# Kernel optimization log

Measured on AMD Instinct MI355X. Metric: run time of the kernel, lower is better.

## Reference

```python
import math, functools
import jax, jax.numpy as jnp
from jax import lax
import numpy as np

D_MODEL = 1024
BATCH = 1
SEQ = 16384
DEPTH = 1
DEC_BATCH = 32
DEC_SEQ = 1
PAST_LEN = 16384
PAGE_SIZE = 128

HEAD_DIM = 64
N_NSA_HEADS = 8
N_KV = 2
N_RET_HEADS = 8
RET_DK = 64
RET_DV = 64
D_NSA = N_NSA_HEADS * HEAD_DIM
D_RET = N_RET_HEADS * RET_DV
D_MIX = D_NSA + D_RET
CMP_BLOCK = 32
CMP_STRIDE = 16
CMP_HID = 128
SLC_BLOCK = 64
N_SEL = 16
WINDOW = 512
Q_BLOCK = 128
RET_CHUNK = 128
N_BUCKETS = 32
REL_MAX_DIST = 1024
D_FF = 2816
CONV_W = 3
RMS_EPS = 1e-6
GN_EPS = 1e-5
ROPE_BASE = 10000.0
NEG_INF = -1e30
FORCE_SCORE = 1e4
SPLITS = (D_NSA, 2 * N_KV * HEAD_DIM, 2 * N_KV * HEAD_DIM, 2 * N_KV * HEAD_DIM, 3 * N_NSA_HEADS, N_RET_HEADS * RET_DK, N_RET_HEADS * RET_DK, D_RET, D_RET)
D_IN = D_NSA + 6 * N_KV * HEAD_DIM + 3 * N_NSA_HEADS + 2 * N_RET_HEADS * RET_DK + 2 * D_RET


def rmsnorm(x, g):
    xf = x.astype(jnp.float32)
    y = xf * lax.rsqrt(jnp.mean(xf * xf, axis=-1, keepdims=True) + RMS_EPS)
    return (y * g).astype(x.dtype)


def adaln(c, w, b):
    mod = jax.nn.silu(c) @ w + b
    return [m[:, None, :] for m in jnp.split(mod, 6, axis=-1)]


def rel_bucket(dist):
    n = jnp.maximum(dist, 0)
    max_exact = N_BUCKETS // 2
    nf = jnp.maximum(n, 1).astype(jnp.float32)
    large = max_exact + (jnp.log(nf / max_exact) / math.log(REL_MAX_DIST / max_exact) * (N_BUCKETS - max_exact)).astype(jnp.int32)
    return jnp.where(n < max_exact, n, jnp.minimum(large, N_BUCKETS - 1))


def head_bias(dist, table):
    tq, n = dist.shape
    b = jnp.take(table, rel_bucket(dist), axis=0)
    return b.reshape(tq, n, N_KV, N_NSA_HEADS // N_KV).transpose(2, 3, 0, 1)


def masked_softmax(s, mask):
    s = jnp.where(mask, s.astype(jnp.float32), NEG_INF)
    return jax.nn.softmax(s, axis=-1) * mask


def rope(x, pos):
    half = x.shape[-1] // 2
    inv = ROPE_BASE ** (-jnp.arange(half, dtype=jnp.float32) / half)
    ang = pos.astype(jnp.float32)[:, None] * inv[None, :]
    cos, sin = jnp.cos(ang)[None, :, None, :], jnp.sin(ang)[None, :, None, :]
    x1, x2 = x[..., :half].astype(jnp.float32), x[..., half:].astype(jnp.float32)
    return jnp.concatenate([x1 * cos - x2 * sin, x1 * sin + x2 * cos], axis=-1).astype(x.dtype)


def split_projection(hn, w_in):
    B, T = hn.shape[:2]
    cuts = [int(v) for v in np.cumsum(SPLITS)[:-1]]
    q_a, kv_c, kv_s, kv_w, gt, q_r, k_r, v_r, g_r = jnp.split(hn @ w_in, cuts, axis=-1)
    kvs = lambda a: a.reshape(B, T, 2, N_KV, HEAD_DIM)
    gates = jax.nn.sigmoid(gt.astype(jnp.float32)).reshape(B, T, 3, N_NSA_HEADS).astype(hn.dtype)
    return (q_a.reshape(B, T, N_NSA_HEADS, HEAD_DIM), kvs(kv_c), kvs(kv_s), kvs(kv_w), gates,
            q_r.reshape(B, T, N_RET_HEADS, RET_DK), k_r.reshape(B, T, N_RET_HEADS, RET_DK),
            v_r.reshape(B, T, N_RET_HEADS, RET_DV), g_r)


def compress(k, pe, w1, w2):
    B, L, G, dh = k.shape
    kc = k.reshape(B, L // CMP_STRIDE, CMP_STRIDE, G, dh)
    lo = jnp.einsum('bnlgd,ldh->bngh', kc, w1[:CMP_STRIDE])
    hi = jnp.einsum('bnlgd,ldh->bngh', kc, w1[CMP_STRIDE:])
    pe_term = jnp.einsum('ld,ldh->h', pe, w1)
    hid = jax.nn.gelu(lo[:, :-1] + hi[:, 1:] + pe_term)
    return jnp.einsum('bngh,he->bnge', hid, w2)


def cmp_to_slc(imp, ns):
    nc = imp.shape[-1]
    r = SLC_BLOCK // CMP_STRIDE
    pad = [(0, 0)] * (imp.ndim - 1) + [(1, r * ns - nc)]
    pp = jnp.pad(imp, pad)
    return pp[..., :r * ns].reshape(*imp.shape[:-1], ns, r).sum(-1) + pp[..., r::r]


def nsa_attend(q, t_pos, kcmp, vcmp, ks_blk, vs_blk, kw, vw, w_pos, gates, table):
    B, Tq = q.shape[:2]
    G, R = N_KV, N_NSA_HEADS // N_KV
    qg = q.reshape(B, Tq, G, R, HEAD_DIM) * (HEAD_DIM ** -0.5)
    nc = kcmp.shape[1]
    c_end = CMP_STRIDE * jnp.arange(nc) + (CMP_BLOCK - 1)
    d_c = t_pos[:, None] - c_end[None, :]
    s_c = jnp.einsum('btgrd,bngd->bgrtn', qg, kcmp) + head_bias(d_c, table)
    p_c = masked_softmax(s_c, d_c >= 0)
    o_c = jnp.einsum('bgrtn,bngd->btgrd', p_c.astype(vcmp.dtype), vcmp)
    ns = ks_blk.shape[1]
    n_sel = min(N_SEL, ns)
    imp = cmp_to_slc(p_c.sum(axis=2), ns)
    blk = jnp.arange(ns)
    cur = t_pos // SLC_BLOCK
    valid = blk[None, :] * SLC_BLOCK <= t_pos[:, None]
    forced = (blk[None, :] == 0) | (blk[None, :] == cur[:, None]) | (blk[None, :] == cur[:, None] - 1)
    score = jnp.where(valid, jnp.where(forced, FORCE_SCORE, imp), NEG_INF)
    _, idx = lax.top_k(score, n_sel)
    b_i = jnp.arange(B)[:, None, None, None]
    g_i = jnp.arange(G)[None, :, None, None]
    k_sel = ks_blk[b_i, idx, :, g_i]
    v_sel = vs_blk[b_i, idx, :, g_i]
    s_pos = idx[..., None] * SLC_BLOCK + jnp.arange(SLC_BLOCK)
    d_s = t_pos[None, None, :, None, None] - s_pos
    bias_s = jnp.moveaxis(table.reshape(N_BUCKETS, G, R)[rel_bucket(d_s), g_i[..., None]], -1, 2)
    s_s = jnp.einsum('btgrd,bgtkld->bgrtkl', qg, k_sel) + bias_s
    p_s = masked_softmax(s_s.reshape(B, G, R, Tq, -1), (d_s >= 0).reshape(B, G, 1, Tq, -1)).reshape(s_s.shape)
    o_s = jnp.einsum('bgrtkl,bgtkld->btgrd', p_s.astype(v_sel.dtype), v_sel)
    d_w = t_pos[:, None] - w_pos[None, :]
    s_w = jnp.einsum('btgrd,bsgd->bgrts', qg, kw) + head_bias(d_w, table)
    p_w = masked_softmax(s_w, (d_w >= 0) & (d_w <= WINDOW) & (w_pos >= 0)[None, :])
    o_w = jnp.einsum('bgrts,bsgd->btgrd', p_w.astype(vw.dtype), vw)
    g = gates.reshape(B, Tq, 3, G, R, 1)
    o = g[:, :, 0] * o_c + g[:, :, 1] * o_s + g[:, :, 2] * o_w
    return o.reshape(B, Tq, D_NSA)


def nsa_prompt(q_a, kv_c, kv_s, kv_w, gates, lp, table):
    B, S = q_a.shape[:2]
    kcmp = compress(kv_c[:, :, 0], lp['cmp_pe_k'], lp['w_cmp1_k'], lp['w_cmp2_k'])
    vcmp = compress(kv_c[:, :, 1], lp['cmp_pe_v'], lp['w_cmp1_v'], lp['w_cmp2_v'])
    ks_blk = kv_s[:, :, 0].reshape(B, S // SLC_BLOCK, SLC_BLOCK, N_KV, HEAD_DIM)
    vs_blk = kv_s[:, :, 1].reshape(B, S // SLC_BLOCK, SLC_BLOCK, N_KV, HEAD_DIM)
    kw_pad = jnp.pad(kv_w, ((0, 0), (WINDOW, 0), (0, 0), (0, 0), (0, 0)))

    def one_block(i):
        start = i * Q_BLOCK
        qb = lax.dynamic_slice_in_dim(q_a, start, Q_BLOCK, axis=1)
        gb = lax.dynamic_slice_in_dim(gates, start, Q_BLOCK, axis=1)
        kwb = lax.dynamic_slice_in_dim(kw_pad, start, Q_BLOCK + WINDOW, axis=1)
        t_pos = start + jnp.arange(Q_BLOCK)
        w_pos = start - WINDOW + jnp.arange(Q_BLOCK + WINDOW)
        return nsa_attend(qb, t_pos, kcmp, vcmp, ks_blk, vs_blk, kwb[:, :, 0], kwb[:, :, 1], w_pos, gb, table)

    o = lax.map(one_block, jnp.arange(S // Q_BLOCK))
    return jnp.moveaxis(o, 0, 1).reshape(B, S, D_NSA), kv_w[:, -WINDOW:]


def nsa_sample(q_a, kv_c, kv_s, kv_w, gates, lp, table, cache_c, cache_s, win_buf, page_table):
    B, T = q_a.shape[:2]
    P = page_table.shape[1] * PAGE_SIZE
    L = P + T
    Lp = -(-L // SLC_BLOCK) * SLC_BLOCK
    t_pos = P + jnp.arange(T)

    def full_rows(cache, new):
        past = cache[page_table].reshape(B, P, 2, N_KV, HEAD_DIM)
        rows = jnp.concatenate([past, new.astype(past.dtype)], axis=1)
        return jnp.pad(rows, ((0, 0), (0, Lp - L), (0, 0), (0, 0), (0, 0)))

    c_rows = full_rows(cache_c, kv_c)
    s_rows = full_rows(cache_s, kv_s)
    kcmp = compress(c_rows[:, :, 0], lp['cmp_pe_k'], lp['w_cmp1_k'], lp['w_cmp2_k'])
    vcmp = compress(c_rows[:, :, 1], lp['cmp_pe_v'], lp['w_cmp1_v'], lp['w_cmp2_v'])
    ks_blk = s_rows[:, :, 0].reshape(B, Lp // SLC_BLOCK, SLC_BLOCK, N_KV, HEAD_DIM)
    vs_blk = s_rows[:, :, 1].reshape(B, Lp // SLC_BLOCK, SLC_BLOCK, N_KV, HEAD_DIM)
    win = jnp.concatenate([win_buf.astype(kv_w.dtype), kv_w], axis=1)
    w_pos = P - win_buf.shape[1] + jnp.arange(win.shape[1])
    o = nsa_attend(q_a, t_pos, kcmp, vcmp, ks_blk, vs_blk, win[:, :, 0], win[:, :, 1], w_pos, gates, table)
    return o, win[:, -WINDOW:]


def retention_scan(q, k, v, s0, chunk):
    B, T, H, dk = q.shape
    dv = v.shape[-1]
    n_ch = T // chunk
    log_g = jnp.log1p(-jnp.exp2(-5.0 - jnp.arange(H, dtype=jnp.float32)))
    n = jnp.arange(chunk, dtype=jnp.float32)
    diff = n[:, None] - n[None, :]
    decay_in = jnp.where(diff >= 0, jnp.exp(jnp.maximum(diff, 0.0)[None] * log_g[:, None, None]), 0.0)
    decay_q = jnp.exp((n[None, :] + 1.0) * log_g[:, None]).T[None, :, :, None]
    decay_k = jnp.exp((chunk - 1.0 - n)[None, :] * log_g[:, None]).T[None, :, :, None]
    decay_c = jnp.exp(chunk * log_g)[None, :, None, None]

    def to_chunks(a):
        return jnp.moveaxis(a.astype(jnp.float32).reshape(B, n_ch, chunk, H, a.shape[-1]), 1, 0)

    def step(s, inp):
        qc, kc, vc = inp
        att = jnp.einsum('bnhd,bmhd->bhnm', qc, kc) * decay_in
        o = jnp.einsum('bhnm,bmhe->bnhe', att, vc) + jnp.einsum('bnhd,bhde->bnhe', qc, s) * decay_q
        s = s * decay_c + jnp.einsum('bmhd,bmhe->bhde', kc * decay_k, vc)
        return s, o

    s, o = lax.scan(step, s0.astype(jnp.float32), (to_chunks(q), to_chunks(k), to_chunks(v)))
# ... rest of the reference not shown
```

## Files before the change

kernel.hip:

```cpp
#include <hip/hip_runtime.h>
#include <cstdio>
#include <cstdint>

#ifndef DBG_SKIP_MIX
#define DBG_SKIP_MIX 0
#endif
#ifndef DBG_NO_NSA
#define DBG_NO_NSA 0
#endif
#ifndef PROBE_DUP
#define PROBE_DUP -1
#endif
#ifndef MK_ONE_LAUNCH
#define MK_ONE_LAUNCH 1
#endif

#define LAS __attribute__((address_space(3)))
typedef unsigned short bf16_t;
typedef short bf16x8 __attribute__((ext_vector_type(8)));
typedef float f32x4 __attribute__((ext_vector_type(4)));
typedef float f32x2 __attribute__((ext_vector_type(2)));
typedef float f32x16 __attribute__((ext_vector_type(16)));
typedef unsigned u32x4 __attribute__((ext_vector_type(4)));
typedef unsigned u32x2 __attribute__((ext_vector_type(2)));
// ... 300 lines not shown
        f(e >> 5, n0 + (e & 31), s); }
    __syncthreads();
}

__device__ __forceinline__ int map_win(int n) { return n < 1280 ? n : (n < 3328 ? n + 24 : (n < 3352 ? n - 2048 : -1)); }
struct TrDesc { const float* src; bf16_t* dst; int ldsrc, K, n0, k0, mode; };
__device__ __forceinline__ void tr_load(const TrDesc& d, float (&v)[8]) {
    const int tid = threadIdx.x, nn = tid & 63, kk0 = tid >> 6; const int n = d.n0 + nn; const int sc = (d.mode == 1) ? map_win(n) : n;
#pragma unroll
    for (int i = 0; i < 8; ++i) { const int kk = kk0 + 8 * i; v[i] = (sc >= 0) ? d.src[(size_t)(d.k0 + kk) * d.ldsrc + sc] : 0.f; }
}
__device__ __forceinline__ void tr_store(float* t, const TrDesc& d, const float (&v)[8]) {
    const int tid = threadIdx.x, nn = tid & 63, kk0 = tid >> 6;
#pragma unroll
    for (int i = 0; i < 8; ++i) t[nn * 65 + kk0 + 8 * i] = v[i];
    __syncthreads();
    const int r = tid >> 3, ks = (tid & 7) * 8; const float* row = t + r * 65 + ks;
    u32x4 w; w.x = cvt_pk_bf16(row[0], row[1]); w.y = cvt_pk_bf16(row[2], row[3]); w.z = cvt_pk_bf16(row[4], row[5]); w.w = cvt_pk_bf16(row[6], row[7]);
    *(u32x4*)(d.dst + (size_t)(d.n0 + r) * d.K + d.k0 + ks) = w;
    __syncthreads();
}
__device__ __forceinline__ void tr_unit(float* t, const float* src, int ldsrc, bf16_t* dst, int K, int n0, int k0, int mode) {
    const int tid = threadIdx.x, nn = tid & 63, kk0 = tid >> 6;
    const int n = n0 + nn; const int sc = (mode == 1) ? map_win(n) : n;
#pragma unroll
    for (int i = 0; i < 8; ++i) { const int kk = kk0 + 8 * i; t[nn * 65 + kk] = (sc >= 0) ? src[(size_t)(k0 + kk) * ldsrc + sc] : 0.f; }
    __syncthreads();
    const int r = tid >> 3, ks = (tid & 7) * 8; const float* row = t + r * 65 + ks;
    u32x4 w; w.x = cvt_pk_bf16(row[0], row[1]); w.y = cvt_pk_bf16(row[2], row[3]); w.z = cvt_pk_bf16(row[4], row[5]); w.w = cvt_pk_bf16(row[6], row[7]);
    *(u32x4*)(dst + (size_t)(n0 + r) * K + k0 + ks) = w;
    __syncthreads();
}

__device__ __forceinline__ void phase0(const Params& p, unsigned char* lds) {
    const int tid = threadIdx.x, G = gridDim.x, bid = blockIdx.x;
    unsigned char* ws = p.ws;
    bf16_t* WinT = (bf16_t*)(ws + WS_WIN_T); bf16_t* WoutT = (bf16_t*)(ws + WS_WOUT_T); bf16_t* WupT = (bf16_t*)(ws + WS_WUP_T); bf16_t* WdnT = (bf16_t*)(ws + WS_WDN_T);
    bf16_t* W1T = (bf16_t*)(ws + WS_W1T); bf16_t* W2T = (bf16_t*)(ws + WS_W2T);
    float* t = (float*)lds;
    constexpr int U_ADA = 96, U_WIN = 16 * 56, U_WOUT = 16 * 16, U_WUP = 16 * 88, U_WDN = 44 * 16, U_W1 = 2 * 32 * 2, U_W2 = 2 * 2, U_PE = 16;
    constexpr int B_ADA = 0, B_WIN = B_ADA + U_ADA, B_WOUT = B_WIN + U_WIN, B_WUP = B_WOUT + U_WOUT, B_WDN = B_WUP + U_WUP, B_W1 = B_WDN + U_WDN, B_W2 = B_W1 + U_W1, B_PE = B_W2 + U_W2, B_END = B_PE + U_PE;
    {
        auto desc = [&](int u) -> TrDesc { TrDesc d;
            if (u < B_WOUT) { const int v = u - B_WIN; d = TrDesc{p.w_in, WinT, 3352, 1024, (v % 56) * 64, (v / 56) * 64, 1}; }
            else if (u < B_WUP) { const int v = u - B_WOUT; d = TrDesc{p.w_out, WoutT, 1024, 1024, (v % 16) * 64, (v / 16) * 64, 0}; }
            else if (u < B_WDN) { const int v = u - B_WUP; d = TrDesc{p.w_up, WupT, 5632, 1024, (v % 88) * 64, (v / 88) * 64, 0}; }
            else if (u < B_W1) { const int v = u - B_WDN; d = TrDesc{p.w_down, WdnT, 1024, 2816, (v % 16) * 64, (v / 16) * 64, 0}; }
            else if (u < B_W2) { const int v = u - B_W1; const int kv = v >> 6, w = v & 63; d = TrDesc{kv ? p.w1_v : p.w1_k, W1T + (size_t)kv * 128 * 2048, 128, 2048, (w & 1) * 64, (w >> 1) * 64, 0}; }
            else { const int v = u - B_W2; const int kv = v >> 1, w = v & 1; d = TrDesc{kv ? p.w2_v : p.w2_k, W2T + (size_t)kv * 64 * 128, 64, 128, 0, w * 64, 0}; }
            return d; };
        int u = B_WIN + bid; float cur[8], nxt[8];
        if (u < B_PE) { TrDesc dc = desc(u); tr_load(dc, cur);
            for (;;) { const int un = u + G; const bool more = un < B_PE; TrDesc dn = dc; if (more) { dn = desc(un); tr_load(dn, nxt); }
                tr_store(t, dc, cur);
                if (!more) break;
#pragma unroll
                for (int i = 0; i < 8; ++i) cur[i] = nxt[i];
                dc = dn; u = un; } }
    }
    for (int u = bid; u < B_END; u += G) {
        if (u >= B_WIN && u < B_PE) continue;
        if (u < B_WIN) {
            const int ks = u / 12, cc = u % 12; float* st = t;
            for (int i = tid; i < 33 * 128; i += 512) { const int row = i >> 7, k = i & 127; const float c = (row == 0) ? p.c_p[ks * 128 + k] : p.c_s[(size_t)(row - 1) * 1024 + ks * 128 + k]; st[i] = c / (1.0f + __expf(-c)); }
            __syncthreads();
            const int col = cc * 512 + tid; float acc[33];
#pragma unroll
            for (int r = 0; r < 33; ++r) acc[r] = 0.f;
            const float* wp = p.w_ada + (size_t)(ks * 128) * 6144 + col;
            for (int k0 = 0; k0 < 128; k0 += 8) { float wv[8];
#pragma unroll
                for (int u8 = 0; u8 < 8; ++u8) wv[u8] = wp[(size_t)(k0 + u8) * 6144];
                __builtin_amdgcn_sched_barrier(0);
#pragma unroll
                for (int u8 = 0; u8 < 8; ++u8)
#pragma unroll
                    for (int r = 0; r < 33; ++r) acc[r] += st[r * 128 + k0 + u8] * wv[u8]; }
            float* mp = (float*)(ws + WS_MODP) + (size_t)ks * 33 * 6144 + col;
#pragma unroll
            for (int r = 0; r < 33; ++r) mp[(size_t)r * 6144] = acc[r];
            __syncthreads();
        } else if (u < B_WOUT) { const int v = u - B_WIN; tr_unit(t, p.w_in, 3352, WinT, 1024, (v % 56) * 64, (v / 56) * 64, 1); }
        else if (u < B_WUP) { const int v = u - B_WOUT; tr_unit(t, p.w_out, 1024, WoutT, 1024, (v % 16) * 64, (v / 16) * 64, 0); }
        else if (u < B_WDN) { const int v = u - B_WUP; tr_unit(t, p.w_up, 5632, WupT, 1024, (v % 88) * 64, (v / 88) * 64, 0); }
        else if (u < B_W1) { const int v = u - B_WDN; tr_unit(t, p.w_down, 1024, WdnT, 2816, (v % 16) * 64, (v / 16) * 64, 0); }
        else if (u < B_W2) { const int v = u - B_W1; const int kv = v >> 6, w = v & 63; tr_unit(t, kv ? p.w1_v : p.w1_k, 128, W1T + (size_t)kv * 128 * 2048, 2048, (w & 1) * 64, (w >> 1) * 64, 0); }
        else if (u < B_PE) { const int v = u - B_W2; const int kv = v >> 1, w = v & 1; tr_unit(t, kv ? p.w2_v : p.w2_k, 64, W2T + (size_t)kv * 64 * 128, 128, 0, w * 64, 0); }
        else {
            const int kv = (u - B_PE) >> 3, sl = (u - B_PE) & 7; const float* pe = kv ? p.pe_v : p.pe_k; const float* w1 = kv ? p.w1_v : p.w1_k;
            const int hh = tid & 127, q = tid >> 7; float s = 0.f; const int kb = sl * 256 + q * 64;
            for (int k0 = kb; k0 < kb + 64; k0 += 16) { float wv[16], pv[16];
#pragma unroll
// ... 102 lines not shown
        else if (pn < 11) { bdst = (bf16_t*)(ws + WS_VR) + (pn - 9) * 256; ld = 512; }
        else { bdst = (bf16_t*)(ws + WS_GR) + (pn - 11) * 256; ld = 512; }
#pragma unroll
        for (int ai = 0; ai < 2; ++ai)
#pragma unroll
            for (int m = 0; m < 4; ++m) { const int row = row0 + ai * 128 + m * 16;
#pragma unroll
                for (int bj = 0; bj < 2; ++bj)
#pragma unroll
                    for (int n = 0; n < 2; ++n) { const int c = cb + bj * 128 + n * 16; const f32x4 v = acc[ai][bj][m][n];
                        u32x2 w; w.x = cvt_pk_bf16(v[0] * sc, v[1] * sc); w.y = cvt_pk_bf16(v[2] * sc, v[3] * sc);
                        *(u32x2*)(bdst + (size_t)row * ld + c) = w;
                        if (fdst != nullptr && row >= rmin) *(f32x4*)(fdst + (size_t)row * 256 + c) = v; } }
    }
};
__device__ __forceinline__ void phase2(const Params& p, unsigned char* lds) {
    const int G = gridDim.x, bid = blockIdx.x;
    const bf16_t* HN = (const bf16_t*)(p.ws + WS_HN); const bf16_t* WinT = (const bf16_t*)(p.ws + WS_WIN_T);
    {
        pg8::Gemm g{HN, WinT, SEQ, NZ, 1024}; pg8::StaticOrder S; S.init(SEQ, NZ, G, bid);
        EpiWin E{p.ws, p.out};
        pg8::gemm_phase<EpiWin, pg8::StaticOrder, true, true>((LAS unsigned char*)lds, g, S, E);
    }
    __syncthreads();
    float* zs = (float*)(p.ws + WS_ZS); float* out = p.out;
    for (int u = G - 1 - bid; u < NZ / 32; u += G) {
        skinny32_unit(lds, HN + (size_t)SEQ * 1024, WinT, 1024, u * 32, [&](int m, int n, float v) {
            zs[(size_t)m * NZ + n] = v;
            if (n >= ZC_KVC && n < ZC_KVS) out[O_CMP_S + (size_t)m * 256 + (n - ZC_KVC)] = v;
            else if (n >= ZC_KVS && n < ZC_KVW) out[O_SLC_S + (size_t)m * 256 + (n - ZC_KVS)] = v;
            else if (n >= ZC_KVW && n < ZC_QR) out[O_WIN_S + ((size_t)m * 512 + 511) * 256 + (n - ZC_KVW)] = v;
        });
    }
}


__device__ __forceinline__ float log2_gamma(int h) { return log1pf(-exp2f(-5.0f - (float)h)) * 1.4426950408889634f; }

__device__ __forceinline__ void ret_uc_unit(const Params& p, unsigned char* lds, int c, int h) {
    int tid_op = threadIdx.x; asm volatile("" : "+v"(tid_op));
    const int tid = tid_op, wid = tid >> 6, lane = tid & 63;
    bf16_t* KT = (bf16_t*)lds;
    bf16_t* VT = KT + 64 * 136;
    const bf16_t* KR = (const bf16_t*)(p.ws + WS_KR); const bf16_t* VR = (const bf16_t*)(p.ws + WS_VR);
    const float* rc = (const float*)(p.ws + WS_ROPE); const float* rs = rc + (size_t)16385 * 32;
    const float l2g = log2_gamma(h);
    {
        const int m = tid & 127, jq = tid >> 7; const int tok = c * 128 + m;
        const bf16x8 x1 = *(const bf16x8*)(KR + (size_t)tok * 512 + h * 64 + jq * 8), x2 = *(const bf16x8*)(KR + (size_t)tok * 512 + h * 64 + 32 + jq * 8);
        const float sc = 0.125f * exp2f(-(float)m * l2g);
#pragma unroll
        for (int e = 0; e < 8; ++e) { const int j = jq * 8 + e; const float cs = rc[(size_t)tok * 32 + j], sn = rs[(size_t)tok * 32 + j];
            const float a = bf2f((bf16_t)x1[e]), b = bf2f((bf16_t)x2[e]);
            KT[j * 136 + m] = f2bf((a * cs - b * sn) * sc); KT[(j + 32) * 136 + m] = f2bf((a * sn + b * cs) * sc); }
        const bf16x8 v0 = *(const bf16x8*)(VR + (size_t)tok * 512 + h * 64 + jq * 16), v1 = *(const bf16x8*)(VR + (size_t)tok * 512 + h * 64 + jq * 16 + 8);
#pragma unroll
        for (int e = 0; e < 8; ++e) { VT[(jq * 16 + e) * 136 + m] = (bf16_t)v0[e]; VT[(jq * 16 + 8 + e) * 136 + m] = (bf16_t)v1[e]; }
    }
    __syncthreads();
    if (wid < 4) {
        const int r = lane & 31, hh = lane >> 5, dk0 = (wid >> 1) * 32, dv0 = (wid & 1) * 32;
        f32x16 acc;
#pragma unroll
        for (int i = 0; i < 16; ++i) acc[i] = 0.f;
#pragma unroll
        for (int ks = 0; ks < 8; ++ks) { const bf16x8 a = *(const bf16x8*)(KT + (dk0 + r) * 136 + ks * 16 + 8 * hh), b = *(const bf16x8*)(VT + (dv0 + r) * 136 + ks * 16 + 8 * hh);
// ... 273 lines not shown
                const float mnew = fmaxf(mrun[cb], mx), alpha = __expf(mrun[cb] - mnew); mrun[cb] = mnew;
                float ps = 0.f;
#pragma unroll
                for (int i = 0; i < 16; ++i) { sc[i] = __expf(sc[i] - mnew); ps += sc[i]; }
                ps += __shfl_xor(ps, 32); lrun[cb] = lrun[cb] * alpha + ps;
#pragma unroll
                for (int dt = 0; dt < 2; ++dt)
#pragma unroll
                    for (int i = 0; i < 16; ++i) o[cb][dt][i] *= alpha;
#pragma unroll
                for (int s2 = 0; s2 < 2; ++s2) {
                    u32x4 pw; pw.x = cvt_pk_bf16(sc[8 * s2 + 0], sc[8 * s2 + 1]); pw.y = cvt_pk_bf16(sc[8 * s2 + 2], sc[8 * s2 + 3]); pw.z = cvt_pk_bf16(sc[8 * s2 + 4], sc[8 * s2 + 5]); pw.w = cvt_pk_bf16(sc[8 * s2 + 6], sc[8 * s2 + 7]);
                    const bf16x8 pb = __builtin_bit_cast(bf16x8, pw); const int mb = sub * 32 + 16 * s2 + 4 * hh;
#pragma unroll
                    for (int dt = 0; dt < 2; ++dt) { const u32x2 l0 = *(const u32x2*)(VT + (dt * 32 + r) * 136 + mb), l1 = *(const u32x2*)(VT + (dt * 32 + r) * 136 + mb + 8);
                        const bf16x8 a = __builtin_bit_cast(bf16x8, (u32x4){l0.x, l0.y, l1.x, l1.y});
                        o[cb][dt] = __builtin_amdgcn_mfma_f32_32x32x16_bf16(a, pb, o[cb][dt], 0, 0, 0); }
                }
            }
        }
    }
    float* OW = (float*)(p.ws + WS_OW); const float* gts = (const float*)(p.ws + WS_GATES);
#pragma unroll
    for (int cb = 0; cb < 2; ++cb) { const int tq = q0 + cb * 32 + r; const float sc = gts[(size_t)tq * 24 + 16 + head] / lrun[cb];
#pragma unroll
        for (int dt = 0; dt < 2; ++dt)
#pragma unroll
            for (int gq = 0; gq < 4; ++gq) { const int d = dt * 32 + 8 * gq + 4 * hh;
                *(f32x4*)(OW + (size_t)tq * 512 + head * 64 + d) = (f32x4){o[cb][dt][gq * 4 + 0] * sc, o[cb][dt][gq * 4 + 1] * sc, o[cb][dt][gq * 4 + 2] * sc, o[cb][dt][gq * 4 + 3] * sc}; } }
    __syncthreads();
}


__device__ __forceinline__ unsigned wave_max_u32(unsigned x) {
    unsigned y;
    y = (unsigned)__builtin_amdgcn_update_dpp((int)x, (int)x, 0x111, 0xf, 0xf, false); x = x > y ? x : y;
    y = (unsigned)__builtin_amdgcn_update_dpp((int)x, (int)x, 0x112, 0xf, 0xf, false); x = x > y ? x : y;
    y = (unsigned)__builtin_amdgcn_update_dpp((int)x, (int)x, 0x114, 0xf, 0xf, false); x = x > y ? x : y;
    y = (unsigned)__builtin_amdgcn_update_dpp((int)x, (int)x, 0x118, 0xf, 0xf, false); x = x > y ? x : y;
    const unsigned a = (unsigned)__builtin_amdgcn_readlane((int)x, 15), b = (unsigned)__builtin_amdgcn_readlane((int)x, 31), c = (unsigned)__builtin_amdgcn_readlane((int)x, 47), d = (unsigned)__builtin_amdgcn_readlane((int)x, 63);
    const unsigned ab = a > b ? a : b, cd = c > d ? c : d; return ab > cd ? ab : cd;
}
__device__ __forceinline__ void nsa_unit(const Params& p, unsigned char* lds, int g, int tt) {
    int tid_op = threadIdx.x; asm volatile("" : "+v"(tid_op));
    const int tid = tid_op, wid = tid >> 6, lane = tid & 63, r = lane & 31, hh = lane >> 5;
    float* imp = (float*)lds;
    bf16_t* Ks = (bf16_t*)(lds + 65536);
    bf16_t* VT = (bf16_t*)(lds + 65536 + 18432);
    float* lut = (float*)(lds + 131072);
    int* idxs = (int*)(lds + 147584) + wid * 128;
    unsigned long long* masks = (unsigned long long*)(lds + 151680);
    unsigned short* act = (unsigned short*)(lds + 153728);
    int* nact_p = (int*)(lds + 154240);
    const bf16_t* QA = (const bf16_t*)(p.ws + WS_QA); const bf16_t* KCMP = (const bf16_t*)(p.ws + WS_KCMP);
    const bf16_t* KVS = (const bf16_t*)(p.ws + WS_KVS); const bf16_t* VST = (const bf16_t*)(p.ws + WS_VST) + (size_t)g * 64 * SEQ;
    const float* bl = (const float*)(p.ws + WS_BIAS); const float* gts = (const float*)(p.ws + WS_GATES);
    const int t0 = tt * 64, tw0 = t0 + wid * 8;
    const int hr = r >> 3, ti = r & 7, tq = tw0 + ti, head = g * 4 + hr;
    for (int i = tid; i < 64 * 256; i += 512) imp[i] = 0.f;
    for (int i = tid; i < 4 * 1025; i += 512) { const int hd = i / 1025, n = i % 1025; lut[hd * 1032 + n] = bl[(g * 4 + hd) * 1032 + n]; }
    bf16x8 qf[4];
#pragma unroll
    for (int ks = 0; ks < 4; ++ks) qf[ks] = *(const bf16x8*)(QA + (size_t)tq * 512 + head * 64 + ks * 16 + 8 * hh);
    const int nkeys = (t0 + 63 >= 31) ? ((t0 + 63 - 31) >> 4) + 1 : 0;
    const float* mylut = lut + hr * 1032;
    float mshc;
    { float ss = 0.f;
#pragma unroll
      for (int ks = 0; ks < 4; ++ks)
#pragma unroll
          for (int e = 0; e < 8; ++e) { const float f = bf2f((bf16_t)qf[ks][e]); ss += f * f; }
      ss += __shfl_xor(ss, 32);
      const float kcm = __uint_as_float(((const unsigned*)(p.ws + WS_KCM))[g]);
      mshc = sqrtf(ss) * kcm * 1.0001f + 1e-3f; }
    __syncthreads();
    mshc += bl[(g * 4 + hr) * 1032 + 1025];
    const float bfar = mylut[1024] - mshc;
    float lrun = 0.f;
    for (int rep1 = 0; rep1 < (PROBE_DUP == 42 ? 2 : 1); ++rep1) { lrun = 0.f;
    for (int kt = 0; kt < nkeys; kt += 128) {
        __syncthreads();
        { const int key = tid >> 2, seg = tid & 3; const bf16_t* src = KCMP + ((size_t)(kt + key) * 2 + g) * 64 + seg * 16;
          *(u32x4*)(Ks + key * 72 + seg * 16) = *(const u32x4*)src; *(u32x4*)(Ks + key * 72 + seg * 16 + 8) = *(const u32x4*)(src + 8); }
        __syncthreads();
        for (int sub = 0; sub < 4; ++sub) {
            const int nb = kt + sub * 32; if (nb >= nkeys) break;
            f32x16 sc;
#pragma unroll
            for (int i = 0; i < 16; ++i) sc[i] = 0.f;
#pragma unroll
            for (int ks = 0; ks < 4; ++ks) { const bf16x8 kf = *(const bf16x8*)(Ks + (sub * 32 + r) * 72 + ks * 16 + 8 * hh); sc = __builtin_amdgcn_mfma_f32_32x32x16_bf16(kf, qf[ks], sc, 0, 0, 0); }
// ... 19 lines not shown
    for (int kt = 0; kt < nkeys; kt += 128) {
        __syncthreads();
        { const int key = tid >> 2, seg = tid & 3; const bf16_t* src = KCMP + ((size_t)(kt + key) * 2 + g) * 64 + seg * 16;
          *(u32x4*)(Ks + key * 72 + seg * 16) = *(const u32x4*)src; *(u32x4*)(Ks + key * 72 + seg * 16 + 8) = *(const u32x4*)(src + 8); }
        { const int key = tid & 127, dq = tid >> 7; const bf16_t* src = KCMP + (size_t)1024 * 128 + ((size_t)(kt + key) * 2 + g) * 64 + dq * 16; const bf16x8 v0 = *(const bf16x8*)src, v1 = *(const bf16x8*)(src + 8);
#pragma unroll
          for (int e = 0; e < 8; ++e) { VT[(dq * 16 + e) * 136 + key] = (bf16_t)v0[e]; VT[(dq * 16 + 8 + e) * 136 + key] = (bf16_t)v1[e]; } }
        __syncthreads();
        for (int sub = 0; sub < 4; ++sub) {
            const int nb = kt + sub * 32; if (nb >= nkeys) break;
            f32x16 sc;
#pragma unroll
            for (int i = 0; i < 16; ++i) sc[i] = 0.f;
#pragma unroll
            for (int ks = 0; ks < 4; ++ks) { const bf16x8 kf = *(const bf16x8*)(Ks + (sub * 32 + r) * 72 + ks * 16 + 8 * hh); sc = __builtin_amdgcn_mfma_f32_32x32x16_bf16(kf, qf[ks], sc, 0, 0, 0); }
            if (tw0 - (16 * (nb + 31) + 31) >= 1024) {
#pragma unroll
                for (int i = 0; i < 16; ++i) sc[i] = __expf(fmaxf(sc[i] + bfar, -80.f)) * inv_l;
            } else {
#pragma unroll
                for (int i = 0; i < 16; ++i) { const int n = nb + (i & 3) + 8 * (i >> 2) + 4 * hh; const int dc = tq - (16 * n + 31); const int di = dc < 0 ? 0 : (dc < 1024 ? dc : 1024);
                    const float pe = __expf(fmaxf(sc[i] + mylut[di] - mshc, -80.f)) * inv_l; sc[i] = (dc >= 0) ? pe : 0.f; }
            }
#pragma unroll
            for (int s2 = 0; s2 < 2; ++s2) {
                u32x4 pw; pw.x = cvt_pk_bf16(sc[8 * s2 + 0], sc[8 * s2 + 1]); pw.y = cvt_pk_bf16(sc[8 * s2 + 2], sc[8 * s2 + 3]); pw.z = cvt_pk_bf16(sc[8 * s2 + 4], sc[8 * s2 + 5]); pw.w = cvt_pk_bf16(sc[8 * s2 + 6], sc[8 * s2 + 7]);
                const bf16x8 pb = __builtin_bit_cast(bf16x8, pw); const int mb = sub * 32 + 16 * s2 + 4 * hh;
                { const u32x2 l0 = *(const u32x2*)(VT + r * 136 + mb), l1 = *(const u32x2*)(VT + r * 136 + mb + 8); const bf16x8 a = __builtin_bit_cast(bf16x8, (u32x4){l0.x, l0.y, l1.x, l1.y}); oc0 = __builtin_amdgcn_mfma_f32_32x32x16_bf16(a, pb, oc0, 0, 0, 0); }
                { const u32x2 l0 = *(const u32x2*)(VT + (32 + r) * 136 + mb), l1 = *(const u32x2*)(VT + (32 + r) * 136 + mb + 8); const bf16x8 a = __builtin_bit_cast(bf16x8, (u32x4){l0.x, l0.y, l1.x, l1.y}); oc1 = __builtin_amdgcn_mfma_f32_32x32x16_bf16(a, pb, oc1, 0, 0, 0); }
            }
            float gs[4], ls[4], px[4];
#pragma unroll
            for (int q = 0; q < 4; ++q) { gs[q] = (sc[4 * q] + sc[4 * q + 1]) + (sc[4 * q + 2] + sc[4 * q + 3]); ls[q] = sc[4 * q + 3];
                gs[q] += __shfl_xor(gs[q], 8); gs[q] += __shfl_xor(gs[q], 16); ls[q] += __shfl_xor(ls[q], 8); ls[q] += __shfl_xor(ls[q], 16); px[q] = __shfl_xor(ls[q], 32); }
            if (hr == 0) {
#pragma unroll
                for (int q = 0; q < 4; ++q) { const float prev = hh ? px[q] : (q > 0 ? px[q > 0 ? q - 1 : 0] : carry); const int j = (nb >> 2) + 2 * q + hh;
                    imp[(wid * 8 + ti) * 256 + j] = gs[q] + prev; }
            }
            carry = px[3];
        }
    }
    {
        const int nsub = (nkeys + 31) >> 5, jn = nsub * 8;
        if (hr == 0 && hh == 0 && jn < 256 && nkeys > 0) imp[(wid * 8 + ti) * 256 + jn] = carry;
    }
    {
        float* ocb = (float*)(p.ws + WS_OC) + (size_t)tq * 512 + head * 64; const float gc = gts[(size_t)tq * 24 + head];
#pragma unroll
        for (int i = 0; i < 16; ++i) { const int d = (i & 3) + 8 * (i >> 2) + 4 * hh; ocb[d] = gc * oc0[i]; ocb[32 + d] = gc * oc1[i]; }
    }
    __builtin_amdgcn_wave_barrier(); asm volatile("s_waitcnt lgkmcnt(0)" ::: "memory");
    for (int rep2 = 0; rep2 < (PROBE_DUP == 43 ? 2 : 1); ++rep2)
    for (int i = 0; i < 8; ++i) {
        const int tk = tw0 + i, cur = tk >> 6; unsigned key[4];
        int nf = 1; if (lane == 0) { idxs[i * 16 + 0] = 0; }
        if (cur >= 1) { if (lane == 0) idxs[i * 16 + nf] = cur; ++nf; }
        if (cur >= 2) { if (lane == 0) idxs[i * 16 + nf] = cur - 1; ++nf; }
#pragma unroll
        for (int k = 0; k < 4; ++k) { const int j = lane + 64 * k; const bool forced = (j == 0) || (j == cur) || (j == cur - 1);
            const float scv = imp[(wid * 8 + i) * 256 + j];
            key[k] = (j <= cur && !forced) ? __float_as_uint(scv) + 1u : 0u; }
        for (int sel = nf; sel < 16; ++sel) {
            unsigned best = key[0] > key[1] ? key[0] : key[1]; const unsigned b2 = key[2] > key[3] ? key[2] : key[3]; best = best > b2 ? best : b2;
            best = wave_max_u32(best);
            int jsel = -1;
            if (best != 0u) {
                const unsigned long long m0 = __ballot(key[0] == best), m1 = __ballot(key[1] == best), m2 = __ballot(key[2] == best), m3 = __ballot(key[3] == best);
                if (m0) jsel = __ffsll((long long)m0) - 1; else if (m1) jsel = 64 + __ffsll((long long)m1) - 1; else if (m2) jsel = 128 + __ffsll((long long)m2) - 1; else jsel = 192 + __ffsll((long long)m3) - 1;
                const int kl = jsel >> 6, ll = jsel & 63;
#pragma unroll
                for (int k = 0; k < 4; ++k) if (k == kl && lane == ll) key[k] = 0u;
            }
            if (lane == 0) idxs[i * 16 + sel] = jsel;
        }
    }
    __builtin_amdgcn_wave_barrier(); asm volatile("s_waitcnt lgkmcnt(0)" ::: "memory");
    float* Mst = (float*)(lds + 155392);
    const int c16 = lane & 15, quad = lane >> 4;
    f32x4 osA[4], osB[4]; float laccA = 0.f, laccB = 0.f;
    for (int rep3 = 0; rep3 < (PROBE_DUP == 44 ? 2 : 1); ++rep3) {
    {
        const float* kbm = (const float*)(p.ws + WS_KBM) + g * 256;
        for (int i = 0; i < 8; ++i) { const int tk = tw0 + i;
            const int jj = (lane < 16) ? idxs[i * 16 + lane] : -1; float km = (jj >= 0) ? kbm[jj] : 0.f;
#pragma unroll
            for (int o = 8; o >= 1; o >>= 1) km = fmaxf(km, __shfl_xor(km, o));
            km = __shfl(km, 0);
            const bf16_t* qp = QA + tk * 512 + g * 256 + lane * 4; const u32x2 qw = *(const u32x2*)qp;
            const float q0 = __uint_as_float(qw.x << 16), q1 = __uint_as_float(qw.x & 0xffff0000u), q2 = __uint_as_float(qw.y << 16), q3 = __uint_as_float(qw.y & 0xffff0000u);
            float ss = q0 * q0 + q1 * q1 + q2 * q2 + q3 * q3;
#pragma unroll
            for (int o = 8; o >= 1; o >>= 1) ss += __shfl_xor(ss, o);
            if ((lane & 15) == 0) Mst[(wid * 8 + i) * 4 + (lane >> 4)] = sqrtf(ss) * km * 1.0001f + 1e-3f; }
    }
    __syncthreads();
// ... 79 lines not shown
    {
        float* fin = imp + wid * 8 * 256;
        laccA += __shfl_xor(laccA, 16); laccA += __shfl_xor(laccA, 32); laccB += __shfl_xor(laccB, 16); laccB += __shfl_xor(laccB, 32);
        float wA[4], wB[4];
#pragma unroll
        for (int hq = 0; hq < 4; ++hq) { const float la = __shfl(laccA, quad * 4 + hq), lb = __shfl(laccB, quad * 4 + hq);
            wA[hq] = gts[(size_t)(tw0 + quad) * 24 + 8 + g * 4 + hq] / la; wB[hq] = gts[(size_t)(tw0 + 4 + quad) * 24 + 8 + g * 4 + hq] / lb; }
#pragma unroll
        for (int dt = 0; dt < 4; ++dt)
#pragma unroll
            for (int hq = 0; hq < 4; ++hq) { fin[quad * 256 + hq * 64 + dt * 16 + c16] = wA[hq] * osA[dt][hq]; fin[(4 + quad) * 256 + hq * 64 + dt * 16 + c16] = wB[hq] * osB[dt][hq]; }
    }
    float* oc = imp + wid * 8 * 256;
    __builtin_amdgcn_wave_barrier(); asm volatile("s_waitcnt lgkmcnt(0)" ::: "memory");
    {
        const float* OW = (const float*)(p.ws + WS_OW); bf16_t* mix = (bf16_t*)(p.ws + WS_MIX);
        const float* OCb = (const float*)(p.ws + WS_OC);
        for (int i = 0; i < 8; ++i) { const int tk = tw0 + i; const f32x4 a = *(const f32x4*)(oc + i * 256 + lane * 4), b = *(const f32x4*)(OW + (size_t)tk * 512 + g * 256 + lane * 4) + *(const f32x4*)(OCb + (size_t)tk * 512 + g * 256 + lane * 4);
            u32x2 w; w.x = cvt_pk_bf16(a[0] + b[0], a[1] + b[1]); w.y = cvt_pk_bf16(a[2] + b[2], a[3] + b[3]); *(u32x2*)(mix + (size_t)tk * 1024 + g * 256 + lane * 4) = w; }
    }
    __syncthreads();
}


template <int K0, int K1> __device__ __forceinline__ void cmp_sample_issue(const Params& p, int u, f32x4 (&v)[33]) {
    int tid = threadIdx.x; asm volatile("" : "+v"(tid)); const int b = u >> 6, kv = (u >> 5) & 1, grp = u & 31; const int p0 = grp * 512;
    const int* pt = p.page_tab + b * 128 + (p0 >> 7);
    int pg[5];
#pragma unroll
    for (int i = 0; i < 5; ++i) pg[i] = pt[(p0 >> 7) + i < 128 ? i : 0];
#pragma unroll
    for (int k = K0; k < K1; ++k) { const int idx = k * 512 + tid, q = idx >> 5, f4 = idx & 31, pos = p0 + q; const int pi = q >> 7;
        const int page = pi == 0 ? pg[0] : (pi == 1 ? pg[1] : (pi == 2 ? pg[2] : (pi == 3 ? pg[3] : pg[4])));
        if (pos < PAST) v[k] = *(const f32x4*)(p.cache_c + (((size_t)page * 128 + (pos & 127)) * 2 + kv) * 128 + f4 * 4);
        else v[k] = (f32x4){0.f, 0.f, 0.f, 0.f}; }
}
constexpr int CS_NPF = 26;
__device__ __forceinline__ void cmp_sample_stream(const Params& p, unsigned char* lds) {
    int tid_op = threadIdx.x; asm volatile("" : "+v"(tid_op));
    const int tid = tid_op, wid = tid >> 6, lane = tid & 63, r = lane & 31, hh = lane >> 5, G = gridDim.x;
    bf16_t* X = (bf16_t*)lds;
    int u = blockIdx.x; if (u >= 2048) return;
    f32x4 v[33];
    cmp_sample_issue<0, CS_NPF>(p, u, v);
    for (;;) {
        const int b = u >> 6, kv = (u >> 5) & 1, grp = u & 31; const int un = u + G; const bool more = un < 2048;
        const bf16_t* W1T = (const bf16_t*)(p.ws + WS_W1T) + (size_t)kv * 128 * 2048; const bf16_t* W2T = (const bf16_t*)(p.ws + WS_W2T) + (size_t)kv * 64 * 128;
        cmp_sample_issue<CS_NPF, 33>(p, u, v);
        { int tid_o = tid; asm volatile("" : "+v"(tid_o));
#pragma unroll
          for (int k = 0; k < 33; ++k) { const int idx = k * 512 + tid_o, q = idx >> 5, f4 = idx & 31;
            u32x2 w; w.x = cvt_pk_bf16(v[k][0], v[k][1]); w.y = cvt_pk_bf16(v[k][2], v[k][3]); *(u32x2*)(X + ((q & 15) * 33 + (q >> 4)) * 136 + f4 * 4) = w; } }
        const float* pet = (const float*)(p.ws + WS_PET) + kv * 1024; float ptsum = 0.f;
#pragma unroll
        for (int s8 = 0; s8 < 8; ++s8) ptsum += pet[s8 * 128 + (tid & 127)];
        const int rt2 = wid & 1, et = (wid >> 1) & 1;
        bf16_t* W2s = (bf16_t*)(lds + 143616);
        { const u32x4 wa = *(const u32x4*)(W2T + tid * 16), wb = *(const u32x4*)(W2T + tid * 16 + 8); *(u32x4*)(W2s + tid * 16) = wa; *(u32x4*)(W2s + tid * 16 + 8) = wb; }
        __syncthreads();
        const int ct = wid & 3, kh = wid >> 2; const int nl0 = (r >> 1), g = r & 1;
        f32x16 acc0, acc1;
#pragma unroll
        for (int i = 0; i < 16; ++i) { acc0[i] = 0.f; acc1[i] = 0.f; }
        const bf16_t* bp = W1T + (size_t)(ct * 32 + r) * 2048 + (16 * kh) * 64 + 8 * hh;
#define CS_BATCH(L0, NL, ISSUE) do { bf16x8 bf[NL][4]; \
            _Pragma("unroll") for (int li = 0; li < NL; ++li) _Pragma("unroll") for (int ks = 0; ks < 4; ++ks) bf[li][ks] = *(const bf16x8*)(bp + ((L0) + li) * 64 + ks * 16); \
            if ((ISSUE) && more) cmp_sample_issue<0, CS_NPF>(p, un, v); \
// ... 215 lines not shown
}
struct EpiUp {
    static constexpr bool PERM = false, AFTER_DRAIN = false;
    unsigned char* ws; float* out;
    __device__ __forceinline__ void operator()(const f32x4 (&acc)[2][2][4][2], const pg8::Unit& u, int wr, int wc, int fr, int fq) const {
        const int pn = u.pn; const int row0 = u.pm * 256 + wr * 64 + fr; const int cb = wc * 32 + 4 * fq;
        bf16_t* bdst = (pn < 11) ? (bf16_t*)(ws + WS_AG) + pn * 256 : (bf16_t*)(ws + WS_AV) + (pn - 11) * 256;
#pragma unroll
        for (int ai = 0; ai < 2; ++ai)
#pragma unroll
            for (int m = 0; m < 4; ++m) { const int row = row0 + ai * 128 + m * 16;
#pragma unroll
                for (int bj = 0; bj < 2; ++bj)
#pragma unroll
                    for (int n = 0; n < 2; ++n) { const int c = cb + bj * 128 + n * 16; const f32x4 v = acc[ai][bj][m][n];
                        u32x2 w; w.x = cvt_pk_bf16(v[0], v[1]); w.y = cvt_pk_bf16(v[2], v[3]);
                        *(u32x2*)(bdst + (size_t)row * DFF + c) = w;
                        if (pn < 11 && row >= SEQ - 2) *(f32x4*)(out + O_CONV_P + (size_t)(row - (SEQ - 2)) * DFF + pn * 256 + c) = v; } }
    }
};
__device__ __forceinline__ void phase8(const Params& p, unsigned char* lds) {
    const int G = gridDim.x, bid = blockIdx.x;
    const bf16_t* HN2 = (const bf16_t*)(p.ws + WS_HN2); const bf16_t* WupT = (const bf16_t*)(p.ws + WS_WUP_T);
    {
        pg8::Gemm g{HN2, WupT, SEQ, 5632, 1024}; pg8::StaticOrder S; S.init(SEQ, 5632, G, bid);
        EpiUp E{p.ws, p.out};
        pg8::gemm_phase<EpiUp, pg8::StaticOrder, true, true>((LAS unsigned char*)lds, g, S, E);
    }
    __syncthreads();
    float* ags = (float*)(p.ws + WS_AGS); float* avs = (float*)(p.ws + WS_AVS); float* out = p.out;
    for (int u = G - 1 - bid; u < 176; u += G)
        skinny32_unit(lds, HN2 + (size_t)SEQ * 1024, WupT, 1024, u * 32, [&](int m, int n, float v) {
            if (n < DFF) { ags[(size_t)m * DFF + n] = v; out[O_CONV_S + ((size_t)m * 2 + 1) * DFF + n] = v; } else avs[(size_t)m * DFF + (n - DFF)] = v; });
}
__device__ __forceinline__ void phase9(const Params& p, unsigned char* lds) {
    const int G = gridDim.x, bid = blockIdx.x, tid = threadIdx.x;
    const bf16_t* AG = (const bf16_t*)(p.ws + WS_AG); const bf16_t* AV = (const bf16_t*)(p.ws + WS_AV); bf16_t* H = (bf16_t*)(p.ws + WS_H);
    const int gt = bid * 512 + tid, GT = G * 512;
    for (int it = gt; it < 512 * 352; it += GT) {
        const int rb = it / 352, cg = it % 352; const int c0 = cg * 8, t0 = rb * 32;
        float w0[8], w1[8], w2[8], cb[8], p2[8], p1[8];
#pragma unroll
        for (int e = 0; e < 8; ++e) { w0[e] = p.conv_w[c0 + e]; w1[e] = p.conv_w[DFF + c0 + e]; w2[e] = p.conv_w[2 * DFF + c0 + e]; cb[e] = p.conv_b[c0 + e]; p2[e] = 0.f; p1[e] = 0.f; }
        if (t0 > 0) { const bf16x8 a = *(const bf16x8*)(AG + (size_t)(t0 - 2) * DFF + c0), b = *(const bf16x8*)(AG + (size_t)(t0 - 1) * DFF + c0);
#pragma unroll
            for (int e = 0; e < 8; ++e) { p2[e] = bf2f((bf16_t)a[e]); p1[e] = bf2f((bf16_t)b[e]); } }
        for (int tb = t0; tb < t0 + 32; tb += 8) {
            bf16x8 av8[8], vv8[8];
#pragma unroll
            for (int r8 = 0; r8 < 8; ++r8) { av8[r8] = *(const bf16x8*)(AG + (size_t)(tb + r8) * DFF + c0); vv8[r8] = *(const bf16x8*)(AV + (size_t)(tb + r8) * DFF + c0); }
            __builtin_amdgcn_sched_barrier(0);
#pragma unroll
            for (int r8 = 0; r8 < 8; ++r8) { float y[8];
#pragma unroll
                for (int e = 0; e < 8; ++e) { const float ag = bf2f((bf16_t)av8[r8][e]); const float cv = cb[e] + w0[e] * p2[e] + w1[e] * p1[e] + w2[e] * ag; y[e] = cv / (1.0f + __expf(-cv)) * bf2f((bf16_t)vv8[r8][e]); p2[e] = p1[e]; p1[e] = ag; }
                u32x4 w; w.x = cvt_pk_bf16(y[0], y[1]); w.y = cvt_pk_bf16(y[2], y[3]); w.z = cvt_pk_bf16(y[4], y[5]); w.w = cvt_pk_bf16(y[6], y[7]);
                *(u32x4*)(H + (size_t)(tb + r8) * DFF + c0) = w; }
        }
    }
    const float* ags = (const float*)(p.ws + WS_AGS); const float* avs = (const float*)(p.ws + WS_AVS); bf16_t* HS = (bf16_t*)(p.ws + WS_HS);
    for (int i = gt; i < NB * DFF; i += GT) { const int b = i / DFF, c = i % DFF;
        const float cv = p.conv_b[c] + p.conv_w[c] * p.st_conv[(size_t)b * 2 * DFF + c] + p.conv_w[DFF + c] * p.st_conv[(size_t)b * 2 * DFF + DFF + c] + p.conv_w[2 * DFF + c] * ags[i];
        HS[i] = f2bf(cv / (1.0f + __expf(-cv)) * avs[i]); }
}
__device__ __forceinline__ void phase10(const Params& p, unsigned char* lds) {
    const int G = gridDim.x, bid = blockIdx.x;
// ... 83 lines not shown
```

Baseline: 1.707 ms.

## Defer weight transposes to idle blocks, use DPP reductions and nontemporal cache loads

Splits the phase-0 weight transpose stream into three lists. Only W_in and the compression weights are transposed up front. W_out/W_up are transposed by blocks left idle after the phase-2 GEMM tail, and W_down by blocks idle after phase 8. Separately, the NSA importance reduction remaps lanes so the head-sum uses DPP quad swizzles instead of shuffles, top-k forced-block handling is folded into the key selection, and compressed-cache loads use nontemporal hints. Deferring transposes relies on each matrix being transposed before the phase that reads it, which depends on grid barriers between phases.

```diff
diff --git a/kernel.hip b/kernel.hip
--- a/kernel.hip
+++ b/kernel.hip
@@ -356,6 +356,33 @@
     __syncthreads();
 }
 
+__device__ __forceinline__ TrDesc tr_desc(const Params& p, int list, int v) {
+    unsigned char* ws = p.ws;
+    bf16_t* WinT = (bf16_t*)(ws + WS_WIN_T); bf16_t* WoutT = (bf16_t*)(ws + WS_WOUT_T); bf16_t* WupT = (bf16_t*)(ws + WS_WUP_T); bf16_t* WdnT = (bf16_t*)(ws + WS_WDN_T);
+    bf16_t* W1T = (bf16_t*)(ws + WS_W1T); bf16_t* W2T = (bf16_t*)(ws + WS_W2T);
+    if (list == 0) {
+        if (v < 896) return TrDesc{p.w_in, WinT, 3352, 1024, (v % 56) * 64, (v / 56) * 64, 1};
+        if (v < 1024) { const int x = v - 896; const int kv = x >> 6, w = x & 63; return TrDesc{kv ? p.w1_v : p.w1_k, W1T + (size_t)kv * 128 * 2048, 128, 2048, (w & 1) * 64, (w >> 1) * 64, 0}; }
+        const int x = v - 1024; const int kv = x >> 1, w = x & 1; return TrDesc{kv ? p.w2_v : p.w2_k, W2T + (size_t)kv * 64 * 128, 64, 128, 0, w * 64, 0};
+    }
+    if (list == 1) {
+        if (v < 256) return TrDesc{p.w_out, WoutT, 1024, 1024, (v % 16) * 64, (v / 16) * 64, 0};
+        const int x = v - 256; return TrDesc{p.w_up, WupT, 5632, 1024, (x % 88) * 64, (x / 88) * 64, 0};
+    }
+    return TrDesc{p.w_down, WdnT, 1024, 2816, (v % 16) * 64, (v / 16) * 64, 0};
+}
+__device__ __forceinline__ void tr_stream(const Params& p, unsigned char* lds, int list, int rank, int nranks) {
+    const int n = (list == 0) ? 1028 : (list == 1 ? 1664 : 704);
+    float* t = (float*)lds; int u = rank; float cur[8], nxt[8];
+    if (u < n) { TrDesc dc = tr_desc(p, list, u); tr_load(dc, cur);
+        for (;;) { const int un = u + nranks; const bool more = un < n; TrDesc dn = dc; if (more) { dn = tr_desc(p, list, un); tr_load(dn, nxt); }
+            tr_store(t, dc, cur);
+            if (!more) break;
+#pragma unroll
+            for (int i = 0; i < 8; ++i) cur[i] = nxt[i];
+            dc = dn; u = un; } }
+}
+__device__ __forceinline__ int idle_rank(int nwg, int G, int bid, int& nranks) { const int R = nwg % G; if (R == 0) { nranks = G; return bid; } nranks = G - R; return bid >= R ? bid - R : -1; }
 __device__ __forceinline__ void phase0(const Params& p, unsigned char* lds) {
     const int tid = threadIdx.x, G = gridDim.x, bid = blockIdx.x;
     unsigned char* ws = p.ws;
@@ -364,24 +391,7 @@
     float* t = (float*)lds;
     constexpr int U_ADA = 96, U_WIN = 16 * 56, U_WOUT = 16 * 16, U_WUP = 16 * 88, U_WDN = 44 * 16, U_W1 = 2 * 32 * 2, U_W2 = 2 * 2, U_PE = 16;
     constexpr int B_ADA = 0, B_WIN = B_ADA + U_ADA, B_WOUT = B_WIN + U_WIN, B_WUP = B_WOUT + U_WOUT, B_WDN = B_WUP + U_WUP, B_W1 = B_WDN + U_WDN, B_W2 = B_W1 + U_W1, B_PE = B_W2 + U_W2, B_END = B_PE + U_PE;
-    {
-        auto desc = [&](int u) -> TrDesc { TrDesc d;
-            if (u < B_WOUT) { const int v = u - B_WIN; d = TrDesc{p.w_in, WinT, 3352, 1024, (v % 56) * 64, (v / 56) * 64, 1}; }
-            else if (u < B_WUP) { const int v = u - B_WOUT; d = TrDesc{p.w_out, WoutT, 1024, 1024, (v % 16) * 64, (v / 16) * 64, 0}; }
-            else if (u < B_WDN) { const int v = u - B_WUP; d = TrDesc{p.w_up, WupT, 5632, 1024, (v % 88) * 64, (v / 88) * 64, 0}; }
-            else if (u < B_W1) { const int v = u - B_WDN; d = TrDesc{p.w_down, WdnT, 1024, 2816, (v % 16) * 64, (v / 16) * 64, 0}; }
-            else if (u < B_W2) { const int v = u - B_W1; const int kv = v >> 6, w = v & 63; d = TrDesc{kv ? p.w1_v : p.w1_k, W1T + (size_t)kv * 128 * 2048, 128, 2048, (w & 1) * 64, (w >> 1) * 64, 0}; }
-            else { const int v = u - B_W2; const int kv = v >> 1, w = v & 1; d = TrDesc{kv ? p.w2_v : p.w2_k, W2T + (size_t)kv * 64 * 128, 64, 128, 0, w * 64, 0}; }
-            return d; };
-        int u = B_WIN + bid; float cur[8], nxt[8];
-        if (u < B_PE) { TrDesc dc = desc(u); tr_load(dc, cur);
-            for (;;) { const int un = u + G; const bool more = un < B_PE; TrDesc dn = dc; if (more) { dn = desc(un); tr_load(dn, nxt); }
-                tr_store(t, dc, cur);
-                if (!more) break;
-#pragma unroll
-                for (int i = 0; i < 8; ++i) cur[i] = nxt[i];
-                dc = dn; u = un; } }
-    }
+    tr_stream(p, lds, 0, bid, G);
     for (int u = bid; u < B_END; u += G) {
         if (u >= B_WIN && u < B_PE) continue;
         if (u < B_WIN) {
@@ -550,6 +560,7 @@
             else if (n >= ZC_KVW && n < ZC_QR) out[O_WIN_S + ((size_t)m * 512 + 511) * 256 + (n - ZC_KVW)] = v;
         });
     }
+    { int nr; const int rk = idle_rank((SEQ / 256) * (NZ / 256), G, bid, nr); if (rk >= 0) tr_stream(p, lds, 1, rk, nr); }
 }
 
 
@@ -889,6 +900,8 @@
 }
 
 
+__device__ __forceinline__ float dpp_quad_xor1(float x) { const int v = __builtin_bit_cast(int, x); return __builtin_bit_cast(float, __builtin_amdgcn_update_dpp(v, v, 0xB1, 0xf, 0xf, false)); }
+__device__ __forceinline__ float dpp_quad_xor2(float x) { const int v = __builtin_bit_cast(int, x); return __builtin_bit_cast(float, __builtin_amdgcn_update_dpp(v, v, 0x4E, 0xf, 0xf, false)); }
 __device__ __forceinline__ unsigned wave_max_u32(unsigned x) {
     unsigned y;
     y = (unsigned)__builtin_amdgcn_update_dpp((int)x, (int)x, 0x111, 0xf, 0xf, false); x = x > y ? x : y;
@@ -913,7 +926,7 @@
     const bf16_t* KVS = (const bf16_t*)(p.ws + WS_KVS); const bf16_t* VST = (const bf16_t*)(p.ws + WS_VST) + (size_t)g * 64 * SEQ;
     const float* bl = (const float*)(p.ws + WS_BIAS); const float* gts = (const float*)(p.ws + WS_GATES);
     const int t0 = tt * 64, tw0 = t0 + wid * 8;
-    const int hr = r >> 3, ti = r & 7, tq = tw0 + ti, head = g * 4 + hr;
+    const int hr = r & 3, ti = r >> 2, tq = tw0 + ti, head = g * 4 + hr;
     for (int i = tid; i < 64 * 256; i += 512) imp[i] = 0.f;
     for (int i = tid; i < 4 * 1025; i += 512) { const int hd = i / 1025, n = i % 1025; lut[hd * 1032 + n] = bl[(g * 4 + hd) * 1032 + n]; }
     bf16x8 qf[4];
@@ -999,7 +1012,7 @@
             float gs[4], ls[4], px[4];
 #pragma unroll
             for (int q = 0; q < 4; ++q) { gs[q] = (sc[4 * q] + sc[4 * q + 1]) + (sc[4 * q + 2] + sc[4 * q + 3]); ls[q] = sc[4 * q + 3];
-                gs[q] += __shfl_xor(gs[q], 8); gs[q] += __shfl_xor(gs[q], 16); ls[q] += __shfl_xor(ls[q], 8); ls[q] += __shfl_xor(ls[q], 16); px[q] = __shfl_xor(ls[q], 32); }
+                gs[q] += dpp_quad_xor1(gs[q]); gs[q] += dpp_quad_xor2(gs[q]); ls[q] += dpp_quad_xor1(ls[q]); ls[q] += dpp_quad_xor2(ls[q]); px[q] = __shfl_xor(ls[q], 32); }
             if (hr == 0) {
 #pragma unroll
                 for (int q = 0; q < 4; ++q) { const float prev = hh ? px[q] : (q > 0 ? px[q > 0 ? q - 1 : 0] : carry); const int j = (nb >> 2) + 2 * q + hh;
@@ -1021,14 +1034,11 @@
     for (int rep2 = 0; rep2 < (PROBE_DUP == 43 ? 2 : 1); ++rep2)
     for (int i = 0; i < 8; ++i) {
         const int tk = tw0 + i, cur = tk >> 6; unsigned key[4];
-        int nf = 1; if (lane == 0) { idxs[i * 16 + 0] = 0; }
-        if (cur >= 1) { if (lane == 0) idxs[i * 16 + nf] = cur; ++nf; }
-        if (cur >= 2) { if (lane == 0) idxs[i * 16 + nf] = cur - 1; ++nf; }
 #pragma unroll
         for (int k = 0; k < 4; ++k) { const int j = lane + 64 * k; const bool forced = (j == 0) || (j == cur) || (j == cur - 1);
-            const float scv = imp[(wid * 8 + i) * 256 + j];
-            key[k] = (j <= cur && !forced) ? __float_as_uint(scv) + 1u : 0u; }
-        for (int sel = nf; sel < 16; ++sel) {
+            const float scv = forced ? 1e4f : imp[(wid * 8 + i) * 256 + j];
+            key[k] = (j <= cur) ? __float_as_uint(scv) + 1u : 0u; }
+        for (int sel = 0; sel < 16; ++sel) {
             unsigned best = key[0] > key[1] ? key[0] : key[1]; const unsigned b2 = key[2] > key[3] ? key[2] : key[3]; best = best > b2 ? best : b2;
             best = wave_max_u32(best);
             int jsel = -1;
@@ -1174,7 +1184,7 @@
 #pragma unroll
     for (int k = K0; k < K1; ++k) { const int idx = k * 512 + tid, q = idx >> 5, f4 = idx & 31, pos = p0 + q; const int pi = q >> 7;
         const int page = pi == 0 ? pg[0] : (pi == 1 ? pg[1] : (pi == 2 ? pg[2] : (pi == 3 ? pg[3] : pg[4])));
-        if (pos < PAST) v[k] = *(const f32x4*)(p.cache_c + (((size_t)page * 128 + (pos & 127)) * 2 + kv) * 128 + f4 * 4);
+        if (pos < PAST) v[k] = __builtin_nontemporal_load((const f32x4*)(p.cache_c + (((size_t)page * 128 + (pos & 127)) * 2 + kv) * 128 + f4 * 4));
         else v[k] = (f32x4){0.f, 0.f, 0.f, 0.f}; }
 }
 constexpr int CS_NPF = 26;
@@ -1456,6 +1466,7 @@
     for (int u = G - 1 - bid; u < 176; u += G)
         skinny32_unit(lds, HN2 + (size_t)SEQ * 1024, WupT, 1024, u * 32, [&](int m, int n, float v) {
             if (n < DFF) { ags[(size_t)m * DFF + n] = v; out[O_CONV_S + ((size_t)m * 2 + 1) * DFF + n] = v; } else avs[(size_t)m * DFF + (n - DFF)] = v; });
+    { int nr; const int rk = idle_rank((SEQ / 256) * (5632 / 256), G, bid, nr); if (rk >= 0) tr_stream(p, lds, 2, rk, nr); }
 }
 __device__ __forceinline__ void phase9(const Params& p, unsigned char* lds) {
     const int G = gridDim.x, bid = blockIdx.x, tid = threadIdx.x;
```

Result: faster. 1.669 ms (-2.3%).
